# Kernel tuning notes

Measured on AMD Instinct MI355X. Metric: run time of the kernel, lower is better.

The kernel has to match this reference:

```python
import jax, jax.numpy as jnp
from jax import lax

D_MODEL = 1024
BATCH = 8
SEQ = 4096
DEPTH = 4
DEC_BATCH = 32
DEC_SEQ = 16
PAST_LEN = 2048

CHUNK = 64
Q_BLOCK = 128
N_MEM = 256
EPS = 1e-6
FOX_HEADS = 16
FOX_HEAD_DIM = D_MODEL // FOX_HEADS
FOX_WIDTH = FOX_HEADS * FOX_HEAD_DIM
FOX_IN = 3 * FOX_WIDTH + FOX_HEADS + FOX_WIDTH
FOX_SCALE = FOX_HEAD_DIM ** -0.5
MLA_HEADS = 16
MLA_NOPE = 64
MLA_ROPE = 32
MLA_V = 64
MLA_Q_LORA = 384
MLA_KV_LORA = 256
MLA_DOWN = MLA_Q_LORA + MLA_KV_LORA + MLA_ROPE
MLA_SCALE = (MLA_NOPE + MLA_ROPE) ** -0.5
ROPE_THETA = 10000.0
X_HEADS = 4
X_HEAD_DIM = D_MODEL // X_HEADS
X_WIDTH = X_HEADS * X_HEAD_DIM
X_SCALE = X_HEAD_DIM ** -0.5
D_FF = ((8 * D_MODEL + 3 * 256 - 1) // (3 * 256)) * 256
N_FOX = (DEPTH + 1) // 2
N_MLA = DEPTH // 2


def rms_normalize(x):
    x32 = x.astype(jnp.float32)
    return (x32 * lax.rsqrt(jnp.mean(x32 * x32, axis=-1, keepdims=True) + EPS)).astype(x.dtype)


def rmsnorm(x, g):
    return rms_normalize(x) * g


def rope(x, pos):
    half = x.shape[-1] // 2
    inv = ROPE_THETA ** (-jnp.arange(half, dtype=jnp.float32) / half)
    ang = pos.astype(jnp.float32)[:, None] * inv[None, :]
    if x.ndim == 4:
        ang = ang[:, None, :]
    cos, sin = jnp.cos(ang), jnp.sin(ang)
    x1 = x[..., :half].astype(jnp.float32)
    x2 = x[..., half:].astype(jnp.float32)
    return jnp.concatenate([x1 * cos - x2 * sin, x1 * sin + x2 * cos], axis=-1).astype(x.dtype)


def masked_softmax(scores, mask):
    return jax.nn.softmax(jnp.where(mask, scores, -jnp.inf), axis=-1)


def sweep_query_blocks(block_fn, q_arrays, q_pos):
    t = q_pos.shape[0]
    if t <= Q_BLOCK:
        return block_fn(*q_arrays, q_pos)
    nb = t // Q_BLOCK
    blocks = tuple(jnp.moveaxis(a.reshape((a.shape[0], nb, Q_BLOCK) + a.shape[2:]), 1, 0) for a in q_arrays)
    out = lax.map(lambda args: block_fn(*args), blocks + (q_pos.reshape(nb, Q_BLOCK),))
    out = jnp.moveaxis(out, 0, 1)
    return out.reshape((out.shape[0], t) + out.shape[3:])


def fox_mixer(h, q_pos, past, w_in, b_f, w_out):
    b, t, _ = h.shape
    proj = h @ w_in
    q, k, v, f_pre, gate = jnp.split(proj, [FOX_WIDTH, 2 * FOX_WIDTH, 3 * FOX_WIDTH, 3 * FOX_WIDTH + FOX_HEADS], axis=-1)
    q = q.reshape(b, t, FOX_HEADS, FOX_HEAD_DIM)
    k = k.reshape(b, t, FOX_HEADS, FOX_HEAD_DIM)
    v = v.reshape(b, t, FOX_HEADS, FOX_HEAD_DIM)
    logf = jax.nn.log_sigmoid((f_pre + b_f).astype(jnp.float32))
    if past is None:
        k_all, v_all, lf_all, k_pos = k, v, logf, q_pos
    else:
        k_all = jnp.concatenate([past[0], k], axis=1)
        v_all = jnp.concatenate([past[1], v], axis=1)
        lf_all = jnp.concatenate([past[2].astype(jnp.float32), logf], axis=1)
        k_pos = jnp.arange(k_all.shape[1], dtype=jnp.int32)
    cum = jnp.cumsum(lf_all, axis=1)
    ck = jnp.moveaxis(cum, 1, 2)[:, :, None, :]
    cq_all = cum[:, -t:]

    def block(qb, cqb, pq):
        s = jnp.einsum('bqhd,bkhd->bhqk', qb, k_all).astype(jnp.float32) * FOX_SCALE
        s = s + jnp.moveaxis(cqb, 1, 2)[..., None] - ck
        mask = k_pos[None, :] <= pq[:, None]
        p = masked_softmax(s, mask).astype(v_all.dtype)
        return jnp.einsum('bhqk,bkhd->bqhd', p, v_all)

    o = sweep_query_blocks(block, (q, cq_all), q_pos)
    o = o.reshape(b, t, FOX_WIDTH) * jax.nn.sigmoid(gate)
    return o @ w_out, (k, v, logf.astype(h.dtype))


def mla_mixer(h, q_pos, past, w_a, g_q, g_kv, w_qb, w_kvb, w_out):
    b, t, _ = h.shape
    a = h @ w_a
    c_q, c_kv, k_r = jnp.split(a, [MLA_Q_LORA, MLA_Q_LORA + MLA_KV_LORA], axis=-1)
    q = (rmsnorm(c_q, g_q) @ w_qb).reshape(b, t, MLA_HEADS, MLA_NOPE + MLA_ROPE)
    q_nope, q_rope = jnp.split(q, [MLA_NOPE], axis=-1)
    q_rope = rope(q_rope, q_pos)
    c_kv = rmsnorm(c_kv, g_kv)
    k_r = rope(k_r, q_pos)
    if past is None:
        ckv_all, kr_all, k_pos = c_kv, k_r, q_pos
    else:
        ckv_all = jnp.concatenate([past[0], c_kv], axis=1)
        kr_all = jnp.concatenate([past[1], k_r], axis=1)
        k_pos = jnp.arange(ckv_all.shape[1], dtype=jnp.int32)
    kv = (ckv_all @ w_kvb).reshape(b, ckv_all.shape[1], MLA_HEADS, MLA_NOPE + MLA_V)
    k_nope, v = jnp.split(kv, [MLA_NOPE], axis=-1)
    k_chunk = k_pos // CHUNK

    def block(qn, qr, pq):
        s = (jnp.einsum('bqhn,bkhn->bhqk', qn, k_nope)
             + jnp.einsum('bqhr,bkr->bhqk', qr, kr_all)).astype(jnp.float32) * MLA_SCALE
        mask = k_chunk[None, :] <= (pq // CHUNK)[:, None]
        p = masked_softmax(s, mask).astype(v.dtype)
        return jnp.einsum('bhqk,bkhd->bqhd', p, v)

    o = sweep_query_blocks(block, (q_nope, q_rope), q_pos)
    return o.reshape(b, t, MLA_HEADS * MLA_V) @ w_out, (c_kv, k_r)


def memory_kv(mem, g_mem, w_x_kv):
    m_l = rms_normalize(mem)[None] * g_mem[:, None, None, :]
    kv = jnp.einsum('lbnd,lde->lbne', m_l, w_x_kv)
    k, v = jnp.split(kv, 2, axis=-1)
    shp = (DEPTH, mem.shape[0], mem.shape[1], X_HEADS, X_HEAD_DIM)
    return k.reshape(shp), v.reshape(shp)


def cross_attn(h, mk, mv, w_q, w_o):
    b, t, _ = h.shape
    q = (h @ w_q).reshape(b, t, X_HEADS, X_HEAD_DIM)
    s = jnp.einsum('bqhd,bkhd->bhqk', q, mk).astype(jnp.float32) * X_SCALE
    p = jax.nn.softmax(s, axis=-1).astype(mv.dtype)
    o = jnp.einsum('bhqk,bkhd->bqhd', p, mv).reshape(b, t, X_WIDTH)
    return o @ w_o


def swiglu(h, w_gu, w_down):
    g, u = jnp.split(h @ w_gu, 2, axis=-1)
    return (jax.nn.silu(g) * u) @ w_down


def trunk(x, q_pos, fox_past, mla_past, mem_k, mem_v,
          g_mix, g_cross, g_ffn, g_final,
          w_fox_in, b_fox_f, w_fox_out,
          w_mla_a, g_mla_q, g_mla_kv, w_mla_qb, w_mla_kvb, w_mla_out,
          w_x_q, w_x_o, w_ffn_gu, w_ffn_down):
    fox_k, fox_v, fox_lf, mla_c, mla_r = [], [], [], [], []
    for i in range(DEPTH):
        j = i // 2
        h = rmsnorm(x, g_mix[i])
        if i % 2 == 0:
            past = None if fox_past is None else (fox_past[0][j], fox_past[1][j], fox_past[2][j])
            o, st = fox_mixer(h, q_pos, past, w_fox_in[j], b_fox_f[j], w_fox_out[j])
            fox_k.append(st[0]); fox_v.append(st[1]); fox_lf.append(st[2])
        else:
            past = None if mla_past is None else (mla_past[0][j], mla_past[1][j])
            o, st = mla_mixer(h, q_pos, past, w_mla_a[j], g_mla_q[j], g_mla_kv[j],
                              w_mla_qb[j], w_mla_kvb[j], w_mla_out[j])
            mla_c.append(st[0]); mla_r.append(st[1])
        x = x + o
        x = x + cross_attn(rmsnorm(x, g_cross[i]), mem_k[i], mem_v[i], w_x_q[i], w_x_o[i])
        x = x + swiglu(rmsnorm(x, g_ffn[i]), w_ffn_gu[i], w_ffn_down[i])
    y = rmsnorm(x, g_final)
    return y, jnp.stack(fox_k), jnp.stack(fox_v), jnp.stack(fox_lf), jnp.stack(mla_c), jnp.stack(mla_r)


def setup_inputs(seed: int = 0) -> dict:
    key = jax.random.key(seed)
    ks = iter(jax.random.split(key, 40))
    f32 = jnp.float32

    def nrm(shape, scale=1.0):
        return jax.random.normal(next(ks), shape, f32) * scale

    def gain(shape):
        return 1.0 + 0.05 * nrm(shape)

    d = D_MODEL
    return {
        "x_prompt": nrm((BATCH, SEQ, d)),
        "x_sample": nrm((DEC_BATCH, DEC_SEQ, d)),
        "mem_prompt": nrm((BATCH, N_MEM, d)),
        "cache_fox_k": nrm((N_FOX, DEC_BATCH, PAST_LEN, FOX_HEADS, FOX_HEAD_DIM)),
        "cache_fox_v": nrm((N_FOX, DEC_BATCH, PAST_LEN, FOX_HEADS, FOX_HEAD_DIM)),
        "cache_fox_logf": jax.nn.log_sigmoid(3.0 + 0.5 * nrm((N_FOX, DEC_BATCH, PAST_LEN, FOX_HEADS))),
        "cache_mla_ckv": nrm((N_MLA, DEC_BATCH, PAST_LEN, MLA_KV_LORA)),
        "cache_mla_krope": nrm((N_MLA, DEC_BATCH, PAST_LEN, MLA_ROPE)),
        "cache_mem_k": nrm((DEPTH, DEC_BATCH, N_MEM, X_HEADS, X_HEAD_DIM)),
        "cache_mem_v": nrm((DEPTH, DEC_BATCH, N_MEM, X_HEADS, X_HEAD_DIM)),
        "g_mix": gain((DEPTH, d)),
        "g_cross": gain((DEPTH, d)),
        "g_mem": gain((DEPTH, d)),
        "g_ffn": gain((DEPTH, d)),
        "g_final": gain((d,)),
        "w_fox_in": nrm((N_FOX, d, FOX_IN), d ** -0.5),
        "b_fox_f": 3.0 + 0.5 * nrm((N_FOX, FOX_HEADS)),
        "w_fox_out": nrm((N_FOX, FOX_WIDTH, d), FOX_WIDTH ** -0.5),
        "w_mla_a": nrm((N_MLA, d, MLA_DOWN), d ** -0.5),
        "g_mla_q": gain((N_MLA, MLA_Q_LORA)),
        "g_mla_kv": gain((N_MLA, MLA_KV_LORA)),
        "w_mla_qb": nrm((N_MLA, MLA_Q_LORA, MLA_HEADS * (MLA_NOPE + MLA_ROPE)), MLA_Q_LORA ** -0.5),
        "w_mla_kvb": nrm((N_MLA, MLA_KV_LORA, MLA_HEADS * (MLA_NOPE + MLA_V)), MLA_KV_LORA ** -0.5),
        "w_mla_out": nrm((N_MLA, MLA_HEADS * MLA_V, d), (MLA_HEADS * MLA_V) ** -0.5),
        "w_x_q": nrm((DEPTH, d, X_WIDTH), d ** -0.5),
        "w_x_kv": nrm((DEPTH, d, 2 * X_WIDTH), d ** -0.5),
        "w_x_o": nrm((DEPTH, X_WIDTH, d), X_WIDTH ** -0.5),
        "w_ffn_gu": nrm((DEPTH, d, 2 * D_FF), d ** -0.5),
        "w_ffn_down": nrm((DEPTH, D_FF, d), D_FF ** -0.5),
    }


def reference(x_prompt, x_sample, mem_prompt, cache_fox_k, cache_fox_v, cache_fox_logf,
              cache_mla_ckv, cache_mla_krope, cache_mem_k, cache_mem_v,
              g_mix, g_cross, g_mem, g_ffn, g_final,
              w_fox_in, b_fox_f, w_fox_out,
              w_mla_a, g_mla_q, g_mla_kv, w_mla_qb, w_mla_kvb, w_mla_out,
              w_x_q, w_x_kv, w_x_o, w_ffn_gu, w_ffn_down):
    mem_k_p, mem_v_p = memory_kv(mem_prompt, g_mem, w_x_kv)
    pos_p = jnp.arange(x_prompt.shape[1], dtype=jnp.int32)
    y_prompt, fk_p, fv_p, fl_p, mc_p, mr_p = trunk(
        x_prompt, pos_p, None, None, mem_k_p, mem_v_p,
        g_mix, g_cross, g_ffn, g_final, w_fox_in, b_fox_f, w_fox_out,
        w_mla_a, g_mla_q, g_mla_kv, w_mla_qb, w_mla_kvb, w_mla_out,
        w_x_q, w_x_o, w_ffn_gu, w_ffn_down)
    past_len = cache_fox_k.shape[2]
    pos_s = past_len + jnp.arange(x_sample.shape[1], dtype=jnp.int32)
    y_sample, fk_s, fv_s, fl_s, mc_s, mr_s = trunk(
        x_sample, pos_s, (cache_fox_k, cache_fox_v, cache_fox_logf), (cache_mla_ckv, cache_mla_krope),
        cache_mem_k, cache_mem_v,
        g_mix, g_cross, g_ffn, g_final, w_fox_in, b_fox_f, w_fox_out,
        w_mla_a, g_mla_q, g_mla_kv, w_mla_qb, w_mla_kvb, w_mla_out,
        w_x_q, w_x_o, w_ffn_gu, w_ffn_down)
    return (y_prompt, y_sample,
            fk_p, fv_p, fl_p, mc_p, mr_p, mem_k_p, mem_v_p,
            fk_s, fv_s, fl_s, mc_s, mr_s)
```

## Files before the change

### kernel.hip

```cpp
#include <hip/hip_runtime.h>
#include <cstdint>
#include <cstdio>
#include <cmath>

constexpr int D = 1024, MP = 32768, MS = 512, MT = MP + MS, SEQ = 4096, NBP = 8, NBS = 32, DSEQ = 16, PAST = 2048, NMEM = 256;
constexpr int DFF = 2816, KPAD = 2112;
constexpr float EPS = 1e-6f, LOG2E = 1.4426950408889634f;
constexpr float C2_FOX = 0.125f * LOG2E, C2_MLA = 0.10206207261596575f * LOG2E, C2_X = 0.0625f * LOG2E;

constexpr size_t O_Y = 0;
constexpr size_t O_FKP = (size_t)MT * D;
constexpr size_t O_FVP = O_FKP + (size_t)2 * MP * 1024;
constexpr size_t O_FLP = O_FVP + (size_t)2 * MP * 1024;
constexpr size_t O_MCP = O_FLP + (size_t)2 * MP * 16;
constexpr size_t O_MRP = O_MCP + (size_t)2 * MP * 256;
constexpr size_t O_MKP = O_MRP + (size_t)2 * MP * 32;
constexpr size_t O_MVP = O_MKP + (size_t)4 * 2048 * 1024;
constexpr size_t O_FKS = O_MVP + (size_t)4 * 2048 * 1024;
constexpr size_t O_FVS = O_FKS + (size_t)2 * MS * 1024;
constexpr size_t O_FLS = O_FVS + (size_t)2 * MS * 1024;
constexpr size_t O_MCS = O_FLS + (size_t)2 * MS * 16;
constexpr size_t O_MRS = O_MCS + (size_t)2 * MS * 256;
constexpr size_t O_END = O_MRS + (size_t)2 * MS * 32;

// ... 1214 lines not shown
    LAS float* PO = (LAS float*)(lds + RING_OFF) + wid * 1024; LAS float* PM = (LAS float*)(lds + RING_OFF + 32768) + wid * 32;
#pragma unroll
    for (int db = 0; db < 4; ++db)
#pragma unroll
        for (int r = 0; r < 4; ++r) PO[(4 * g + r) * 64 + 16 * db + li] = o[db][r];
    if (g == 0) { PM[li] = m; PM[16 + li] = l; }
    __syncthreads();
    {
        const int w0 = (wid >> 2) * 4, db = wid & 3; const bf16* GF = (const bf16*)(ws + WS_GF); bf16* OF = (bf16*)(ws + WS_OM);
#pragma unroll
        for (int r = 0; r < 4; ++r) { const int q = 4 * g + r; float mm = -1e30f;
#pragma unroll
            for (int s2 = 0; s2 < 4; ++s2) mm = __builtin_fmaxf(mm, ((LAS float*)(lds + RING_OFF + 32768) + (w0 + s2) * 32)[q]);
            float num = 0.f, den = 0.f;
#pragma unroll
            for (int s2 = 0; s2 < 4; ++s2) { LAS float* pm = (LAS float*)(lds + RING_OFF + 32768) + (w0 + s2) * 32; const float wgt = ex2(pm[q] - mm);
                num += wgt * ((LAS float*)(lds + RING_OFF) + (w0 + s2) * 1024)[q * 64 + 16 * db + li]; den += wgt * pm[16 + q]; }
            const size_t idx = (srow + q) * 1024 + h * 64 + 16 * db + li;
            OF[idx] = (bf16)(pk2(num / den * bf2f(GF[idx]), 0.f) & 0xffffu); }
    }
    __syncthreads();
}
__device__ __forceinline__ void mlas_qprime(KAP a, int L, int it, LAS unsigned char* lds, int wid, int lane) {
    unsigned char* ws = a->ws; const int b = (it < 256) ? (it >> 3) : (it - 256), c = (it < 256) ? (it & 7) : 8, g = lane >> 4, li = lane & 15;
    const bf16* QM = (const bf16*)(ws + WS_QM); const bf16* WKN = (const bf16*)(ws + WS_WKN) + (size_t)L * 256 * 2048;
    bf16* QA = (bf16*)(ws + WS_QA) + (size_t)it * 256 * 288;
    LAS bf16* scr = (LAS bf16*)(lds + RING_OFF + wid * 9216);
    for (int hh = 0; hh < 2; ++hh) { const int h = 2 * wid + hh; const bf16* qrow = QM + ((size_t)MP + b * 16 + li) * 1536 + h * 96; bf16* qa = QA + (size_t)(wid * 32 + hh * 16) * 288;
        const bf16x8 qn0 = *(const bf16x8*)(qrow + 8 * g), qn1 = *(const bf16x8*)(qrow + 32 + 8 * g);
#pragma unroll
        for (int cb = 0; cb < 16; ++cb) { const bf16* wp = WKN + (size_t)(16 * cb + li) * 2048 + h * 128 + 8 * g;
            f32x4 acc = a16::mfma16(qn0, *(const bf16x8*)wp, (f32x4){0.f, 0.f, 0.f, 0.f}); acc = a16::mfma16(qn1, *(const bf16x8*)(wp + 32), acc);
#pragma unroll
            for (int r = 0; r < 4; ++r) scr[(4 * g + r) * 288 + 16 * cb + li] = (bf16)(pk2(acc[r], 0.f) & 0xffffu); }
        *(LAS bf16x8*)(scr + li * 288 + 256 + 8 * g) = *(const bf16x8*)(qrow + 64 + 8 * g);
        LDS_WAIT();
#pragma unroll
        for (int j = 0; j < 9; ++j) *(u32x4*)(qa + (size_t)(lane + 64 * j) * 8) = *(const LAS u32x4*)(scr + (lane + 64 * j) * 8);
        LDS_WAIT(); }
    VM_WAIT(); __syncthreads();
}
__device__ __forceinline__ void mlas_attn(KAP a, int L, int it, LAS unsigned char* lds, unsigned lds0) {
    unsigned char* ws = a->ws; const int b = (it < 256) ? (it >> 3) : (it - 256), c = (it < 256) ? (it & 7) : 8; const bf16* QA = (const bf16*)(ws + WS_QA) + (size_t)it * 256 * 288;
    float* P = (float*)(ws + WS_PART) + ((size_t)(b * 9 + c) * 256) * ms::PROW;
    if (c < 8) { const size_t jb = (size_t)L * 32 + b;
        ms::unit<8>(a->in[I_CCKV] + (jb * 2048 + 256 * c) * 256, a->in[I_CKR] + (jb * 2048 + 256 * c) * 32, 255, QA, P, (LAS char*)(lds + RING_OFF), lds0 + RING_OFF);
    } else { const size_t ro = (size_t)L * MS + b * 16;
        ms::unit<1>(a->out + O_MCS + ro * 256, a->out + O_MRS + ro * 32, 15, QA, P, (LAS char*)(lds + RING_OFF), lds0 + RING_OFF); }
}
__device__ __forceinline__ void mlas_combine(KAP a, int L, LAS unsigned char* lds, int gw, int NGW, int wid, int lane) {
    unsigned char* ws = a->ws; LAS bf16* scr = (LAS bf16*)(lds + RING_OFF + wid * 8192);
    const bf16* WV = (const bf16*)(ws + WS_WMKVR) + (size_t)L * 2048 * 256; bf16* OM = (bf16*)(ws + WS_OM); const int g = lane >> 4, li = lane & 15;
    for (int e = gw; e < 512; e += NGW) { const int b = e >> 4, h = e & 15; const int q = lane >> 2, cg = (lane & 3) * 64;
        const float* P0 = (const float*)(ws + WS_PART) + ((size_t)(b * 9) * 256 + (h >> 1) * 32 + (h & 1) * 16 + q) * ms::PROW; constexpr size_t CS = (size_t)256 * ms::PROW;
        float mm = -1e30f;
#pragma unroll
        for (int c = 0; c < 9; ++c) mm = __builtin_fmaxf(mm, P0[c * CS + 256]);
        float wgt[9], den = 0.f;
#pragma unroll
        for (int c = 0; c < 9; ++c) { wgt[c] = ex2(P0[c * CS + 256] - mm); den += wgt[c] * P0[c * CS + 257]; }
        const float id = 1.0f / den;
        for (int j = 0; j < 64; j += 4) { f32x4 acc = (f32x4){0.f, 0.f, 0.f, 0.f};
#pragma unroll
            for (int c = 0; c < 9; ++c) acc += *(const f32x4*)(P0 + c * CS + cg + j) * wgt[c];
            *(LAS u32x2*)(scr + q * 256 + cg + j) = pg8::pk4(acc * id); }
        LDS_WAIT();
        bf16x8 af[8];
#pragma unroll
        for (int d0 = 0; d0 < 8; ++d0) af[d0] = *(const LAS bf16x8*)(scr + li * 256 + 32 * d0 + 8 * g);
#pragma unroll
        for (int db = 0; db < 4; ++db) { f32x4 acc = (f32x4){0.f, 0.f, 0.f, 0.f}; const bf16* wp = WV + (size_t)(h * 128 + 64 + 16 * db + li) * 256 + 8 * g;
#pragma unroll
            for (int d0 = 0; d0 < 8; ++d0) acc = a16::mfma16(af[d0], *(const bf16x8*)(wp + 32 * d0), acc);
            bf16* O = OM + ((size_t)MP + b * 16 + 4 * g) * 1024 + h * 64 + 16 * db + li; const unsigned w0 = pk2(acc[0], acc[1]), w1 = pk2(acc[2], acc[3]);
            O[0] = (bf16)(w0 & 0xffffu); O[1024] = (bf16)(w0 >> 16); O[2048] = (bf16)(w1 & 0xffffu); O[3072] = (bf16)(w1 >> 16); }
        LDS_WAIT();
    }
}
typedef float f32x2v_t __attribute__((ext_vector_type(2)));
template <int K, class F> __device__ __forceinline__ void thin_tiles(const bf16* A, const bf16* Bt, LAS unsigned char* lds, int vcu, int G, int wave, int lane, F epi) {
    const int g = lane >> 4, li = lane & 15; constexpr int nks = K / 256;
    LAS float* part = (LAS float*)(lds + RING_OFF);
#pragma unroll 1
    for (int tt = vcu; tt < 512; tt += G) { const int rb = tt & 31, cg = tt >> 5;
        const bf16* ap = A + (size_t)(MP + 16 * rb + li) * K + wave * (K / 8) + 8 * g; const bf16* bp = Bt + (size_t)(64 * cg + li) * K + wave * (K / 8) + 8 * g;
        f32x4 acc[4];
#pragma unroll
        for (int nb = 0; nb < 4; ++nb) acc[nb] = (f32x4){0.f, 0.f, 0.f, 0.f};
#pragma unroll
        for (int s0 = 0; s0 < nks; s0 += 4) { bf16x8 a[4], b[4][4]; const bf16x8 z = {0, 0, 0, 0, 0, 0, 0, 0};
#pragma unroll
            for (int u = 0; u < 4; ++u) { const bool on = s0 + u < nks; a[u] = on ? *(const bf16x8*)(ap + 32 * (s0 + u)) : z;
#pragma unroll
                for (int nb = 0; nb < 4; ++nb) b[u][nb] = on ? *(const bf16x8*)(bp + (size_t)nb * 16 * K + 32 * (s0 + u)) : z; }
#pragma unroll
            for (int u = 0; u < 4; ++u)
#pragma unroll
                for (int nb = 0; nb < 4; ++nb) acc[nb] = a16::mfma16(a[u], b[u][nb], acc[nb]); }
#pragma unroll
        for (int nb = 0; nb < 4; ++nb)
#pragma unroll
            for (int r = 0; r < 4; ++r) part[wave * 1024 + (4 * g + r) * 64 + 16 * nb + li] = acc[nb][r];
        __syncthreads();
        const int e = (2 * wave + (lane >> 5)) * 64 + 2 * (lane & 31); float s0v = 0.f, s1v = 0.f;
#pragma unroll
        for (int w = 0; w < 8; ++w) { const f32x2v_t v = *(const LAS f32x2v_t*)(part + w * 1024 + e); s0v += v[0]; s1v += v[1]; }
        epi(MP + 16 * rb + 2 * wave + (lane >> 5), 64 * cg + 2 * (lane & 31), cg, s0v, s1v);
        __syncthreads(); }
}
template <int K> __device__ __forceinline__ void thin_resid(KAP a, const bf16* A, const bf16* Bt, int first, LAS unsigned char* lds, int vcu, int G, int wave, int lane) {
    unsigned char* ws = a->ws; const float* xs = a->in[I_XS] - (size_t)MP * 1024; bf16* XB = (bf16*)(ws + WS_XB); float* SSQ = (float*)(ws + WS_SSQ);
    thin_tiles<K>(A, Bt, lds, vcu, G, wave, lane, [&](int row, int col, int cg, float v0, float v1) {
        const size_t o = (size_t)row * 1024 + col; float x0, x1;
        if (first) { const f32x2v_t xo = *(const f32x2v_t*)(xs + o); x0 = xo[0]; x1 = xo[1]; } else { const unsigned w = *(const unsigned*)(XB + o); x0 = __builtin_bit_cast(float, w << 16); x1 = __builtin_bit_cast(float, w & 0xffff0000u); }
        x0 += v0; x1 += v1; *(unsigned*)(XB + o) = pk2(x0, x1);
        float sq = x0 * x0 + x1 * x1; sq += __shfl_xor(sq, 1); sq += __shfl_xor(sq, 2); sq += __shfl_xor(sq, 4); sq += __shfl_xor(sq, 8); sq += __shfl_xor(sq, 16);
        if ((lane & 31) == 0) SSQ[(size_t)row * 16 + cg] = sq; });
}
__device__ __forceinline__ void thin_xq(KAP a, const bf16* Bt, LAS unsigned char* lds, int vcu, int G, int wave, int lane) {
    unsigned char* ws = a->ws; const bf16* XB = (const bf16*)(ws + WS_XB); bf16* QX = (bf16*)(ws + WS_QX); const float* SSQ = (const float*)(ws + WS_SSQ);
    thin_tiles<1024>(XB, Bt, lds, vcu, G, wave, lane, [&](int row, int col, int, float v0, float v1) {
        const float rs = ssq_rstd16(SSQ, row) * C2_X; *(unsigned*)(QX + (size_t)row * 1024 + col) = pk2(v0 * rs, v1 * rs); });
}
#ifndef DBG_DOUBLE
#define DBG_DOUBLE 0
#endif

constexpr int NPH = 41;
struct Ctx { int lane, wave, G, bx, vcu, gw, NGW; };
__device__ __forceinline__ Ctx mk_ctx() { Ctx c; const int tid = pg8::pg8_tid(); c.lane = tid & 63; c.wave = __builtin_amdgcn_readfirstlane(tid >> 6); int G_ = gridDim.x, bx_ = blockIdx.x; asm volatile("" : "+s"(G_), "+s"(bx_)); c.G = G_; c.bx = bx_;
    c.vcu = (c.G % 8 == 0) ? (c.bx % 8) * (c.G / 8) + c.bx / 8 : c.bx; c.gw = c.vcu * NWAVES + c.wave; c.NGW = c.G * NWAVES; return c; }
#define RSX(ws) pg8::RowScale{(const float*)((ws) + WS_SSQ), 16, 4, 1.0f / 1024.0f}
#define PHASE __device__ __noinline__ void
#define FATPH __device__ __forceinline__ void
__device__ __forceinline__ unsigned char* ws_ptr() { GAS unsigned char* w = (GAS unsigned char*)KA->ws; asm volatile("" : "+s"(w)); return (unsigned char*)w; }
#define WSB(off) ((const bf16*)(ws_ptr() + (off)))
__device__ __forceinline__ const float* in_ptr(int i) { GAS const float* w = (GAS const float*)KA->in[i]; asm volatile("" : "+s"(w)); return (const float*)w; }
__device__ __forceinline__ float* out_ptr() { GAS float* w = (GAS float*)KA->out; asm volatile("" : "+s"(w)); return (float*)w; }

FATPH ph_prologue(KAP a, LAS unsigned char* lds, int pmask) { const Ctx c = mk_ctx(); p0_prologue(a, lds, c.gw, c.NGW, c.wave, c.lane, pmask); __syncthreads(); }
FATPH ph_memkv(LAS unsigned char* lds) { const Ctx c = mk_ctx(); unsigned char* ws = ws_ptr(); float* out = out_ptr();
    pg8::Gemm g{WSB(WS_MB), WSB(WS_WXKV), 2048, 8192, 1024}; pg8::StaticOrder S; S.init(2048, 8192, c.G, c.bx);
    pg8::EpiMemKV E{out + O_MKP, out + O_MVP, (bf16*)(ws + WS_MKB), (bf16*)(ws + WS_MVB)};
    pg8::gemm_phase<pg8::EpiMemKV, pg8::StaticOrder, true, true>(lds + RING_OFF, g, S, E); }
FATPH ph_fox_in(LAS unsigned char* lds, int L) { const Ctx c = mk_ctx(); unsigned char* ws = ws_ptr(); float* out = out_ptr();
    pg8::Gemm g{WSB(WS_XB), WSB(WS_WFI) + (size_t)L * 4352 * 1024, MT, 4352, 1024}; pg8::StaticOrder S; S.init(MT, 4352, c.G, c.bx);
    pg8::EpiFoxIn E{RSX(ws), ws, out, in_ptr(I_BFF) + L * 16, L};
    pg8::gemm_phase<pg8::EpiFoxIn, pg8::StaticOrder, true, true>(lds + RING_OFF, g, S, E); }
FATPH ph_fox_sample(KAP a, LAS unsigned char* lds, int L) { const Ctx c = mk_ctx(); LAS float* red = (LAS float*)(lds + RING_OFF + 65536);
    for (int it = c.vcu; it < 256; it += c.G) { cum_local_sample(a, L, 2 * it, red, c.wave, c.lane); cum_local_sample(a, L, 2 * it + 1, red, c.wave, c.lane); foxs_item(a, L, it, lds, c.wave, c.lane); } }
__device__ __forceinline__ void unit2_of(int e, int& bh, int& qb) { bh = e >> 3; const int k = e & 7, s = (k >> 2) & 1, ii = k & 3, j = 2 * s + (ii >> 1); qb = (ii & 1) ? 7 - j : j; }
__device__ __forceinline__ void unit_of(int e, int& bh, int& qb) { bh = e >> 4; const int k = e & 15, s = (k >> 3) & 1, ii = k & 7, j = 2 * (ii >> 1) + s; qb = (ii & 1) ? 15 - j : j; }
FATPH ph_fox_attn(LAS unsigned char* lds, unsigned lds0) { const Ctx c = mk_ctx(); unsigned char* ws = ws_ptr();
    for (int e0 = c.vcu * 4; e0 < 1024; e0 += c.G * 4) {
        __syncthreads(); cum_local_prompt(KA, e0 >> 3, (LAS float*)(lds + RING_OFF + 65536), c.wave, c.lane);
        for (int i = 0; i < 4; ++i) { int bh, qb; unit2_of(e0 + i, bh, qb); const int b = bh >> 4, h = bh & 15;
            fa::Args A{WSB(WS_QF), 1024, h * 64, WSB(WS_KF), 1024, h * 64, nullptr, WSB(WS_VF), 1024, h * 64, (bf16*)(ws + WS_OM), h * 64,
                       WSB(WS_GF), (const float*)(ws + WS_CB) + (size_t)bh * 4096};
            fa::unit2<0>(A, (long)b * 4096, qb, (LAS char*)(lds + RING_OFF), lds0 + RING_OFF); } } }
FATPH ph_fox_mix(KAP a, LAS unsigned char* lds, unsigned lds0, int L) { const Ctx c = mk_ctx(); unsigned char* ws = ws_ptr(); LAS float* red = (LAS float*)(lds + RING_OFF + 65536);
    const int pos = (c.vcu >> 1) % 5;
    for (int e0 = c.vcu * 4, it = c.vcu; e0 < 1024 || it < 256; e0 += c.G * 4, it += c.G) {
        if (e0 < 1024) { __syncthreads(); cum_local_prompt(a, e0 >> 3, red, c.wave, c.lane); }
#pragma unroll 1
        for (int i = 0; i < 5; ++i) {
            if (i == pos && it < 256) { const Ctx c2 = mk_ctx(); int itv = it; asm volatile("" : "+s"(itv));
                __syncthreads(); cum_local_sample(a, L, 2 * itv, red, c2.wave, c2.lane); cum_local_sample(a, L, 2 * itv + 1, red, c2.wave, c2.lane); foxs_item(a, L, itv, lds, c2.wave, c2.lane); __syncthreads(); }
            if (i < 4 && e0 < 1024) { int ev = e0 + i; asm volatile("" : "+s"(ev)); int bh, qb; unit2_of(ev, bh, qb); const int b = bh >> 4, h = bh & 15;
                fa::Args A{WSB(WS_QF), 1024, h * 64, WSB(WS_KF), 1024, h * 64, nullptr, WSB(WS_VF), 1024, h * 64, (bf16*)(ws + WS_OM), h * 64,
                           WSB(WS_GF), (const float*)(ws + WS_CB) + (size_t)bh * 4096};
                fa::unit2<0>(A, (long)b * 4096, qb, (LAS char*)(lds + RING_OFF), lds0 + RING_OFF); } } } }
template <bool ABLK = false>
FATPH ph_resid(LAS unsigned char* lds, const bf16* A, const bf16* Bt, int K, int first, int dummy = 0) { const Ctx c = mk_ctx(); unsigned char* ws = ws_ptr();
    pg8::Gemm g{A, Bt, MP, 1024, K}; pg8::StaticOrder S; S.init(MP, 1024, c.G, c.bx);
    pg8::EpiResid E{KA->in[I_XP], KA->in[I_XS], first, dummy ? (bf16*)(ws + WS_R1 + (size_t)MT * 4096) : (bf16*)(ws + WS_XB), dummy ? (float*)(ws + WS_R1 + (size_t)MT * 6144) : (float*)(ws + WS_SSQ)};
    pg8::gemm_phase<pg8::EpiResid, pg8::StaticOrder, true, true, ABLK>(lds + RING_OFF, g, S, E); }
FATPH ph_scale_gemm(LAS unsigned char* lds, const bf16* A, const bf16* Bt, int M, int N, int K, const float* ssq, int stride, int ngrp, float inv_n, bf16* O, float scale) { const Ctx c = mk_ctx();
    pg8::Gemm g{A, Bt, M, N, K}; pg8::StaticOrder S; S.init(M, N, c.G, c.bx);
    pg8::EpiScaleBf16 E{pg8::RowScale{ssq, stride, ngrp, inv_n}, O, N, scale};
    pg8::gemm_phase<pg8::EpiScaleBf16, pg8::StaticOrder, true, true>(lds + RING_OFF, g, S, E); }
FATPH ph_cross(LAS unsigned char* lds, unsigned lds0, int layer) { const Ctx c = mk_ctx(); unsigned char* ws = ws_ptr();
    const bf16* QX = WSB(WS_QX); bf16* OX = (bf16*)(ws + WS_OM);
    const bool bal = (c.G == 256); const int nu = bal ? (c.vcu < 128 ? 1 : 3) : 2, ub = bal ? (c.vcu < 128 ? c.vcu : 128 + 3 * (c.vcu - 128)) : c.vcu * 2;
    for (int u0 = ub; u0 < 512; u0 += (bal ? 512 : c.G * 2))
        for (int i = 0; i < nu; ++i) { const int u = u0 + i, bh = u >> 4, qb = u & 15, b = bh >> 2, h = bh & 3; const size_t ko = ((size_t)layer * 2048 + b * 256) * 1024 + h * 256;
            xa::unit<false>(WSB(WS_MKB) + ko, WSB(WS_MVB) + ko, 1024, QX, OX, (size_t)b * 4096 + qb * 256, h * 256, 32, false, (LAS char*)(lds + RING_OFF), lds0 + RING_OFF); }
    for (int e = c.vcu; e < 128; e += c.G) { const int bs = e >> 2, h = e & 3; const size_t ko = ((size_t)(layer * 32 + bs) * 256) * 1024 + h * 256;
        xa::unit<true>(in_ptr(I_CMK) + ko, in_ptr(I_CMV) + ko, 1024, QX, OX, (size_t)MP + bs * 16, h * 256, 16, true, (LAS char*)(lds + RING_OFF), lds0 + RING_OFF); } }
FATPH ph_gu(LAS unsigned char* lds, int layer) { const Ctx c = mk_ctx(); unsigned char* ws = ws_ptr();
    pg8::Gemm g{WSB(WS_XB), WSB(WS_WGU) + (size_t)layer * 5632 * 1024, MT, 5632, 1024}; pg8::StaticOrder S; S.init(MT, 5632, c.G, c.bx);
    pg8::EpiSwiglu E{RSX(ws), (bf16*)(ws + WS_HB)}; pg8::gemm_phase<pg8::EpiSwiglu, pg8::StaticOrder, true, true>(lds + RING_OFF, g, S, E); }
FATPH ph_gu_null(LAS unsigned char* lds, int layer) { const Ctx c = mk_ctx();
    pg8::Gemm g{WSB(WS_XB), WSB(WS_WGU) + (size_t)layer * 5632 * 1024, MT, 5632, 1024}; pg8::StaticOrder S; S.init(MT, 5632, c.G, c.bx);
    pg8::EpiNull E{}; pg8::gemm_phase<pg8::EpiNull, pg8::StaticOrder, true, true>(lds + RING_OFF, g, S, E); }
FATPH ph_mla_a(LAS unsigned char* lds, int L) { const Ctx c = mk_ctx(); unsigned char* ws = ws_ptr(); float* out = out_ptr();
    pg8::Gemm g{WSB(WS_XB), WSB(WS_WMA) + (size_t)L * 768 * 1024, MT, 768, 1024}; pg8::StaticOrder S; S.init(MT, 768, c.G, c.bx);
    pg8::EpiMlaA E{RSX(ws), (float*)(ws + WS_CKVU), (bf16*)(ws + WS_CKVUB), (float*)(ws + WS_SSQKV), (bf16*)(ws + WS_CQ), (float*)(ws + WS_SSQQ), (bf16*)(ws + WS_KRB),
                   out + O_MRP + (size_t)L * MP * 32, out + O_MRS + (size_t)L * MS * 32, (const float*)(ws + WS_ROPC), (const float*)(ws + WS_ROPS)};
    pg8::gemm_phase<pg8::EpiMlaA, pg8::StaticOrder, true, true>(lds + RING_OFF, g, S, E); }
PHASE ph_fixup(KAP a, int L) { const Ctx c = mk_ctx(); ckv_fixup(a, L, c.gw, c.NGW, c.lane); }
FATPH ph_mla_q(LAS unsigned char* lds, int L, int kq) { const Ctx c = mk_ctx(); unsigned char* ws = ws_ptr();
    pg8::Gemm g{WSB(WS_CQ), WSB(WS_WMQ) + (size_t)L * 1536 * 384, MT, 1536, kq}; pg8::StaticOrder S; S.init(MT, 1536, c.G, c.bx);
    pg8::EpiMlaQ E{pg8::RowScale{(const float*)(ws + WS_SSQQ), 8, 2, 1.0f / 384.0f}, (bf16*)(ws + WS_QM), (const float*)(ws + WS_ROPC), (const float*)(ws + WS_ROPS)};
    pg8::gemm_phase<pg8::EpiMlaQ, pg8::StaticOrder, true, false>(lds + RING_OFF, g, S, E); }
PHASE ph_mla_qprime(KAP a, LAS unsigned char* lds, int L, int it) { const Ctx c = mk_ctx(); mlas_qprime(a, L, it, lds, c.wave, c.lane); }
FATPH ph_mla_sample(LAS unsigned char* lds, unsigned lds0, int L) { const Ctx c = mk_ctx(); for (int it = c.vcu; it < 288; it += c.G) { ph_mla_qprime(KA, lds, L, it); mlas_attn(KA, L, it, lds, lds0); } __syncthreads(); }
FATPH ph_mla_attn(LAS unsigned char* lds, unsigned lds0) { const Ctx c = mk_ctx(); unsigned char* ws = ws_ptr();
    for (int e0 = c.vcu * 4; e0 < 1024; e0 += c.G * 4)
        for (int i = 0; i < 4; ++i) { int bh, qb; unit2_of(e0 + i, bh, qb); const int b = bh >> 4, h = bh & 15;
            fa::Args A{WSB(WS_QM), 1536, h * 96, WSB(WS_KVM), 2048, h * 128, WSB(WS_KRB), WSB(WS_KVM), 2048, h * 128 + 64, (bf16*)(ws + WS_OM), h * 64,
                       nullptr, nullptr};
            fa::unit2<1>(A, (long)b * 4096, qb, (LAS char*)(lds + RING_OFF), lds0 + RING_OFF); } }
FATPH ph_mla_comb(LAS unsigned char* lds, int L) { const Ctx c = mk_ctx(); mlas_combine(KA, L, lds, c.gw, c.NGW, c.wave, c.lane); }
PHASE ph_thin_resid(KAP a, LAS unsigned char* lds, const bf16* A, const bf16* Bt, int K, int first) { const Ctx c = mk_ctx(); if (K == 1024) thin_resid<1024>(a, A, Bt, first, lds, c.vcu, c.G, c.wave, c.lane); else thin_resid<DFF>(a, A, Bt, first, lds, c.vcu, c.G, c.wave, c.lane); }
PHASE ph_thin_xq(KAP a, LAS unsigned char* lds, const bf16* Bt) { const Ctx c = mk_ctx(); thin_xq(a, Bt, lds, c.vcu, c.G, c.wave, c.lane); }
PHASE ph_final(KAP a) { const Ctx c = mk_ctx(); final_phase(a, c.gw, c.NGW, c.lane); }
PHASE ph_grid_bar(GAS unsigned* barw, unsigned x, volatile LAS unsigned* st) { XcdBarrier b; b.bar = (unsigned*)barw; b.x = x; b.st = st; xcd_barrier(b); }

__global__ void __launch_bounds__(NWAVES * 64, 2) fwd_kernel(KArgs args) {
    extern __shared__ __attribute__((aligned(16))) unsigned char lds_raw[];
    LAS unsigned char* lds = (LAS unsigned char*)lds_raw;
    volatile LAS unsigned* MISC = (volatile LAS unsigned*)(lds + MISC_OFF);
    const int tid = threadIdx.x;
    const unsigned lds0 = (unsigned)(uintptr_t)lds_raw;
    for (int u = tid; u < (LDS_BYTES - LDSCTL_OFF) / 4; u += NWAVES * 64) ((LAS unsigned*)(lds + LDSCTL_OFF))[u] = 0u;
    __syncthreads();
    const XcdBarrier bar = xcd_barrier_post((unsigned*)(args.ws + WS_CTL) + CW_BAR, MISC + 8);
    const int lo = args.ph_lo, hi = args.ph_hi;
#ifndef DBG_DOUBLE
#define DBG_DOUBLE 0
#endif
#ifndef DBG_P0_AGAIN
#define DBG_P0_AGAIN 0
#endif
#define REP(bit) for (int rep_ = 0; rep_ < ((DBG_DOUBLE & (bit)) ? 2 : 1); ++rep_)
#define IN(k) (lo <= (k) && (k) < hi)
#define SEAM(k) do { if (IN(k) && IN((k) + 1)) { REP(256) ph_grid_bar((GAS unsigned*)bar.bar, bar.x, bar.st); } } while (0)
    if (IN(0)) { ph_prologue(KA, lds, 0x7f); if (DBG_P0_AGAIN) ph_prologue(KA, lds, DBG_P0_AGAIN); }
    SEAM(0);
    if (IN(1)) ph_memkv(lds);
    SEAM(1);
    for (int L = 0; L < 2; ++L) {
        const int pb = 2 + 19 * L;
        if (IN(pb)) { REP(8) ph_fox_in(lds, L); }
        SEAM(pb);
        if (IN(pb + 2)) { if (DBG_DOUBLE & 96) { REP(64) ph_fox_sample(KA, lds, L); REP(32) ph_fox_attn(lds, lds0); } else ph_fox_mix(KA, lds, lds0, L); }
        SEAM(pb + 2);
        if (IN(pb + 3)) { ph_thin_resid(KA, lds, WSB(WS_OM), WSB(WS_WFO) + (size_t)L * 1024 * 1024, 1024, L == 0); if (DBG_DOUBLE & 512) ph_resid(lds, WSB(WS_OM), WSB(WS_WFO) + (size_t)L * 1024 * 1024, 1024, L == 0, 1); ph_resid(lds, WSB(WS_OM), WSB(WS_WFO) + (size_t)L * 1024 * 1024, 1024, L == 0); }
        SEAM(pb + 3);
        for (int sub = 0; sub < 2; ++sub) {
            const int layer = 2 * L + sub, cb = pb + 4 + 10 * sub;
            if (sub == 1) {
                if (IN(pb + 9)) ph_mla_a(lds, L);
                SEAM(pb + 9);
                if (IN(pb + 10)) { ph_fixup(KA, L); ph_mla_q(lds, L, 384);
                    ph_scale_gemm(lds, WSB(WS_CKVUB), WSB(WS_WMKV) + (size_t)L * 2048 * 256, MP, 2048, 256, (const float*)(ws_ptr() + WS_SSQKV), 4, 1, 1.0f / 256.0f, (bf16*)(ws_ptr() + WS_KVM), 1.0f); }
                SEAM(pb + 10);
                if (IN(pb + 11)) { REP(128) ph_mla_sample(lds, lds0, L); REP(32) ph_mla_attn(lds, lds0); }
                SEAM(pb + 11);
                if (IN(pb + 12)) REP(16) ph_mla_comb(lds, L);
                SEAM(pb + 12);
                if (IN(pb + 13)) { ph_thin_resid(KA, lds, WSB(WS_OM), WSB(WS_WMO) + (size_t)L * 1024 * 1024, 1024, 0); if (DBG_DOUBLE & 512) ph_resid(lds, WSB(WS_OM), WSB(WS_WMO) + (size_t)L * 1024 * 1024, 1024, 0, 1); ph_resid(lds, WSB(WS_OM), WSB(WS_WMO) + (size_t)L * 1024 * 1024, 1024, 0); }
                SEAM(pb + 13);
            }
            if (IN(cb)) { ph_thin_xq(KA, lds, WSB(WS_WXQ) + (size_t)layer * 1024 * 1024); ph_scale_gemm(lds, WSB(WS_XB), WSB(WS_WXQ) + (size_t)layer * 1024 * 1024, MP, 1024, 1024, (const float*)(ws_ptr() + WS_SSQ), 16, 4, 1.0f / 1024.0f, (bf16*)(ws_ptr() + WS_QX), C2_X); }
            SEAM(cb);
            if (IN(cb + 1)) REP(2) ph_cross(lds, lds0, layer);
            SEAM(cb + 1);
            if (IN(cb + 2)) { ph_thin_resid(KA, lds, WSB(WS_OM), WSB(WS_WXO) + (size_t)layer * 1024 * 1024, 1024, 0); if (DBG_DOUBLE & 4096) ph_resid(lds, WSB(WS_OM), WSB(WS_WXO) + (size_t)layer * 1024 * 1024, 1024, 0, 1); ph_resid(lds, WSB(WS_OM), WSB(WS_WXO) + (size_t)layer * 1024 * 1024, 1024, 0); }
            SEAM(cb + 2);
            if (IN(cb + 3)) { if (DBG_DOUBLE & 1024) ph_gu_null(lds, layer); REP(8) ph_gu(lds, layer); }
            SEAM(cb + 3);
            if (IN(cb + 4)) { ph_thin_resid(KA, lds, WSB(WS_HB), WSB(WS_WDN) + (size_t)layer * 1024 * 2816, DFF, 0); if (DBG_DOUBLE & 2048) ph_resid<true>(lds, WSB(WS_HB), WSB(WS_WDN) + (size_t)layer * 1024 * 2816, DFF, 0, 1); ph_resid<true>(lds, WSB(WS_HB), WSB(WS_WDN) + (size_t)layer * 1024 * 2816, DFF, 0); }
            SEAM(cb + 4);
        }
    }
    if (IN(40)) ph_final(KA);
#undef IN
#undef SEAM
}

#ifndef DBG_PH_HI
#define DBG_PH_HI NPH
#endif
#ifndef MK_PER_PHASE
#define MK_PER_PHASE 0
#endif
extern "C" void kernel_launch(void* const* d_in, const int* in_sizes, int n_in, void* d_out, int out_size, void* d_ws, size_t ws_size, hipStream_t stream) {
    static int grid = 0;
    if (grid == 0) {
        if (n_in != N_IN || (size_t)out_size != O_END || ws_size < WS_END) { fprintf(stderr, "kernel_launch: unexpected shapes (n_in %d, out %d, ws %zu; need %d, %zu, %zu)\n", n_in, out_size, ws_size, (int)N_IN, (size_t)O_END, (size_t)WS_END); grid = -1; return; }
        int dev = 0, cus = 0, per_cu = 0;
        if (hipGetDevice(&dev) != hipSuccess || hipDeviceGetAttribute(&cus, hipDeviceAttributeMultiprocessorCount, dev) != hipSuccess) { grid = -1; return; }
        if (hipFuncSetAttribute((const void*)fwd_kernel, hipFuncAttributeMaxDynamicSharedMemorySize, LDS_BYTES) != hipSuccess) { fprintf(stderr, "kernel_launch: hipFuncSetAttribute failed\n"); grid = -1; return; }
        if (hipOccupancyMaxActiveBlocksPerMultiprocessor(&per_cu, (const void*)fwd_kernel, NWAVES * 64, LDS_BYTES) != hipSuccess || per_cu < 1) { fprintf(stderr, "kernel_launch: occupancy query reports %d\n", per_cu); }
        (void)hipGetLastError();
        grid = cus;
    }
    if (grid < 0) return;
    if (hipMemsetAsync((char*)d_ws + WS_CTL, 0, CTL_ZERO_BYTES, stream) != hipSuccess) return;
    KArgs a{};
    for (int i = 0; i < N_IN; ++i) a.in[i] = (const float*)d_in[i];
    a.out = (float*)d_out; a.ws = (unsigned char*)d_ws;
#if MK_PER_PHASE
    for (int p = 0; p < NPH; ++p) { a.ph_lo = p; a.ph_hi = p + 1; hipLaunchKernelGGL(fwd_kernel, dim3(grid), dim3(NWAVES * 64), LDS_BYTES, stream, a); }
#else
    a.ph_lo = 0; a.ph_hi = DBG_PH_HI; hipLaunchKernelGGL(fwd_kernel, dim3(grid), dim3(NWAVES * 64), LDS_BYTES, stream, a);
#endif
}
```

Before: 7.644 ms.

## Widen thin decode GEMM tiles to 128 columns and inline phase functions

The thin GEMM used for the decode rows now gives each block a 16x128 tile with eight accumulators instead of 16x64, which halves the tile count and reuses each loaded A fragment across twice as many MFMAs. The partial-sum reduction and the epilogues switch to four-wide vectors, and the per-row sum-of-squares write is adjusted to match. Several phase functions are made templated or force-inlined, and REP hints are added to many phases, which is intended to change code placement and register allocation. In exchange the larger tile raises register and LDS use, leaves fewer tiles to spread across CUs, and the inlining can grow code size.

New measurement: 7.557 ms. Within noise of the previous version (-1.1%).

```diff
diff --git a/kernel.hip b/kernel.hip
--- a/kernel.hip
+++ b/kernel.hip
@@ -1320,45 +1320,46 @@
     const int g = lane >> 4, li = lane & 15; constexpr int nks = K / 256;
     LAS float* part = (LAS float*)(lds + RING_OFF);
 #pragma unroll 1
-    for (int tt = vcu; tt < 512; tt += G) { const int rb = tt & 31, cg = tt >> 5;
-        const bf16* ap = A + (size_t)(MP + 16 * rb + li) * K + wave * (K / 8) + 8 * g; const bf16* bp = Bt + (size_t)(64 * cg + li) * K + wave * (K / 8) + 8 * g;
-        f32x4 acc[4];
-#pragma unroll
-        for (int nb = 0; nb < 4; ++nb) acc[nb] = (f32x4){0.f, 0.f, 0.f, 0.f};
-#pragma unroll
-        for (int s0 = 0; s0 < nks; s0 += 4) { bf16x8 a[4], b[4][4]; const bf16x8 z = {0, 0, 0, 0, 0, 0, 0, 0};
+    for (int tt = vcu; tt < 256; tt += G) { const int rb = tt & 31, cgp = tt >> 5;
+        const bf16* ap = A + (size_t)(MP + 16 * rb + li) * K + wave * (K / 8) + 8 * g; const bf16* bp = Bt + (size_t)(128 * cgp + li) * K + wave * (K / 8) + 8 * g;
+        f32x4 acc[8];
+#pragma unroll
+        for (int nb = 0; nb < 8; ++nb) acc[nb] = (f32x4){0.f, 0.f, 0.f, 0.f};
+#pragma unroll
+        for (int s0 = 0; s0 < nks; s0 += 4) { bf16x8 a[4], b[4][8]; const bf16x8 z = {0, 0, 0, 0, 0, 0, 0, 0};
 #pragma unroll
             for (int u = 0; u < 4; ++u) { const bool on = s0 + u < nks; a[u] = on ? *(const bf16x8*)(ap + 32 * (s0 + u)) : z;
 #pragma unroll
-                for (int nb = 0; nb < 4; ++nb) b[u][nb] = on ? *(const bf16x8*)(bp + (size_t)nb * 16 * K + 32 * (s0 + u)) : z; }
-#pragma unroll
-            for (int u = 0; u < 4; ++u)
-#pragma unroll
-                for (int nb = 0; nb < 4; ++nb) acc[nb] = a16::mfma16(a[u], b[u][nb], acc[nb]); }
-#pragma unroll
-        for (int nb = 0; nb < 4; ++nb)
-#pragma unroll
-            for (int r = 0; r < 4; ++r) part[wave * 1024 + (4 * g + r) * 64 + 16 * nb + li] = acc[nb][r];
+                for (int nb = 0; nb < 8; ++nb) b[u][nb] = on ? *(const bf16x8*)(bp + (size_t)nb * 16 * K + 32 * (s0 + u)) : z; }
+#pragma unroll
+            for (int u = 0; u < 4; ++u) if (s0 + u < nks)
+#pragma unroll
+                for (int nb = 0; nb < 8; ++nb) acc[nb] = a16::mfma16(a[u], b[u][nb], acc[nb]); }
+#pragma unroll
+        for (int nb = 0; nb < 8; ++nb)
+#pragma unroll
+            for (int r = 0; r < 4; ++r) part[wave * 2048 + (4 * g + r) * 128 + 16 * nb + li] = acc[nb][r];
         __syncthreads();
-        const int e = (2 * wave + (lane >> 5)) * 64 + 2 * (lane & 31); float s0v = 0.f, s1v = 0.f;
-#pragma unroll
-        for (int w = 0; w < 8; ++w) { const f32x2v_t v = *(const LAS f32x2v_t*)(part + w * 1024 + e); s0v += v[0]; s1v += v[1]; }
-        epi(MP + 16 * rb + 2 * wave + (lane >> 5), 64 * cg + 2 * (lane & 31), cg, s0v, s1v);
+        const int e = (2 * wave + (lane >> 5)) * 128 + 4 * (lane & 31); f32x4 sv = (f32x4){0.f, 0.f, 0.f, 0.f};
+#pragma unroll
+        for (int w = 0; w < 8; ++w) sv += *(const LAS f32x4*)(part + w * 2048 + e);
+        epi(MP + 16 * rb + 2 * wave + (lane >> 5), 128 * cgp + 4 * (lane & 31), sv);
         __syncthreads(); }
 }
 template <int K> __device__ __forceinline__ void thin_resid(KAP a, const bf16* A, const bf16* Bt, int first, LAS unsigned char* lds, int vcu, int G, int wave, int lane) {
     unsigned char* ws = a->ws; const float* xs = a->in[I_XS] - (size_t)MP * 1024; bf16* XB = (bf16*)(ws + WS_XB); float* SSQ = (float*)(ws + WS_SSQ);
-    thin_tiles<K>(A, Bt, lds, vcu, G, wave, lane, [&](int row, int col, int cg, float v0, float v1) {
-        const size_t o = (size_t)row * 1024 + col; float x0, x1;
-        if (first) { const f32x2v_t xo = *(const f32x2v_t*)(xs + o); x0 = xo[0]; x1 = xo[1]; } else { const unsigned w = *(const unsigned*)(XB + o); x0 = __builtin_bit_cast(float, w << 16); x1 = __builtin_bit_cast(float, w & 0xffff0000u); }
-        x0 += v0; x1 += v1; *(unsigned*)(XB + o) = pk2(x0, x1);
-        float sq = x0 * x0 + x1 * x1; sq += __shfl_xor(sq, 1); sq += __shfl_xor(sq, 2); sq += __shfl_xor(sq, 4); sq += __shfl_xor(sq, 8); sq += __shfl_xor(sq, 16);
-        if ((lane & 31) == 0) SSQ[(size_t)row * 16 + cg] = sq; });
+    thin_tiles<K>(A, Bt, lds, vcu, G, wave, lane, [&](int row, int col, f32x4 v) {
+        const size_t o = (size_t)row * 1024 + col; f32x4 x;
+        if (first) x = *(const f32x4*)(xs + o);
+        else { const u32x2 w = *(const u32x2*)(XB + o); x = (f32x4){__builtin_bit_cast(float, w.x << 16), __builtin_bit_cast(float, w.x & 0xffff0000u), __builtin_bit_cast(float, w.y << 16), __builtin_bit_cast(float, w.y & 0xffff0000u)}; }
+        x += v; *(u32x2*)(XB + o) = (u32x2){pk2(x[0], x[1]), pk2(x[2], x[3])};
+        float sq = (x[0] * x[0] + x[1] * x[1]) + (x[2] * x[2] + x[3] * x[3]); sq += __shfl_xor(sq, 1); sq += __shfl_xor(sq, 2); sq += __shfl_xor(sq, 4); sq += __shfl_xor(sq, 8);
+        if ((lane & 15) == 0) SSQ[(size_t)row * 16 + (col >> 6)] = sq; });
 }
 __device__ __forceinline__ void thin_xq(KAP a, const bf16* Bt, LAS unsigned char* lds, int vcu, int G, int wave, int lane) {
     unsigned char* ws = a->ws; const bf16* XB = (const bf16*)(ws + WS_XB); bf16* QX = (bf16*)(ws + WS_QX); const float* SSQ = (const float*)(ws + WS_SSQ);
-    thin_tiles<1024>(XB, Bt, lds, vcu, G, wave, lane, [&](int row, int col, int, float v0, float v1) {
-        const float rs = ssq_rstd16(SSQ, row) * C2_X; *(unsigned*)(QX + (size_t)row * 1024 + col) = pk2(v0 * rs, v1 * rs); });
+    thin_tiles<1024>(XB, Bt, lds, vcu, G, wave, lane, [&](int row, int col, f32x4 v) {
+        const float rs = ssq_rstd16(SSQ, row) * C2_X; *(u32x2*)(QX + (size_t)row * 1024 + col) = (u32x2){pk2(v[0] * rs, v[1] * rs), pk2(v[2] * rs, v[3] * rs)}; });
 }
 #ifndef DBG_DOUBLE
 #define DBG_DOUBLE 0
@@ -1450,8 +1451,8 @@
                        nullptr, nullptr};
             fa::unit2<1>(A, (long)b * 4096, qb, (LAS char*)(lds + RING_OFF), lds0 + RING_OFF); } }
 FATPH ph_mla_comb(LAS unsigned char* lds, int L) { const Ctx c = mk_ctx(); mlas_combine(KA, L, lds, c.gw, c.NGW, c.wave, c.lane); }
-PHASE ph_thin_resid(KAP a, LAS unsigned char* lds, const bf16* A, const bf16* Bt, int K, int first) { const Ctx c = mk_ctx(); if (K == 1024) thin_resid<1024>(a, A, Bt, first, lds, c.vcu, c.G, c.wave, c.lane); else thin_resid<DFF>(a, A, Bt, first, lds, c.vcu, c.G, c.wave, c.lane); }
-PHASE ph_thin_xq(KAP a, LAS unsigned char* lds, const bf16* Bt) { const Ctx c = mk_ctx(); thin_xq(a, Bt, lds, c.vcu, c.G, c.wave, c.lane); }
+template <int K> FATPH ph_thin_resid(KAP a, LAS unsigned char* lds, const bf16* A, const bf16* Bt, int first) { const Ctx c = mk_ctx(); thin_resid<K>(a, A, Bt, first, lds, c.vcu, c.G, c.wave, c.lane); }
+FATPH ph_thin_xq(KAP a, LAS unsigned char* lds, const bf16* Bt) { const Ctx c = mk_ctx(); thin_xq(a, Bt, lds, c.vcu, c.G, c.wave, c.lane); }
 PHASE ph_final(KAP a) { const Ctx c = mk_ctx(); final_phase(a, c.gw, c.NGW, c.lane); }
 PHASE ph_grid_bar(GAS unsigned* barw, unsigned x, volatile LAS unsigned* st) { XcdBarrier b; b.bar = (unsigned*)barw; b.x = x; b.st = st; xcd_barrier(b); }
 
@@ -1476,7 +1477,7 @@
 #define SEAM(k) do { if (IN(k) && IN((k) + 1)) { REP(256) ph_grid_bar((GAS unsigned*)bar.bar, bar.x, bar.st); } } while (0)
     if (IN(0)) { ph_prologue(KA, lds, 0x7f); if (DBG_P0_AGAIN) ph_prologue(KA, lds, DBG_P0_AGAIN); }
     SEAM(0);
-    if (IN(1)) ph_memkv(lds);
+    if (IN(1)) REP(65536) ph_memkv(lds);
     SEAM(1);
     for (int L = 0; L < 2; ++L) {
         const int pb = 2 + 19 * L;
@@ -1484,36 +1485,37 @@
         SEAM(pb);
         if (IN(pb + 2)) { if (DBG_DOUBLE & 96) { REP(64) ph_fox_sample(KA, lds, L); REP(32) ph_fox_attn(lds, lds0); } else ph_fox_mix(KA, lds, lds0, L); }
         SEAM(pb + 2);
-        if (IN(pb + 3)) { ph_thin_resid(KA, lds, WSB(WS_OM), WSB(WS_WFO) + (size_t)L * 1024 * 1024, 1024, L == 0); if (DBG_DOUBLE & 512) ph_resid(lds, WSB(WS_OM), WSB(WS_WFO) + (size_t)L * 1024 * 1024, 1024, L == 0, 1); ph_resid(lds, WSB(WS_OM), WSB(WS_WFO) + (size_t)L * 1024 * 1024, 1024, L == 0); }
+        if (IN(pb + 3)) { ph_thin_resid<1024>(KA, lds, WSB(WS_OM), WSB(WS_WFO) + (size_t)L * 1024 * 1024, L == 0); if (DBG_DOUBLE & 512) ph_resid(lds, WSB(WS_OM), WSB(WS_WFO) + (size_t)L * 1024 * 1024, 1024, L == 0, 1); ph_resid(lds, WSB(WS_OM), WSB(WS_WFO) + (size_t)L * 1024 * 1024, 1024, L == 0); }
         SEAM(pb + 3);
         for (int sub = 0; sub < 2; ++sub) {
             const int layer = 2 * L + sub, cb = pb + 4 + 10 * sub;
             if (sub == 1) {
-                if (IN(pb + 9)) ph_mla_a(lds, L);
+                if (IN(pb + 9)) REP(32768) ph_mla_a(lds, L);
                 SEAM(pb + 9);
-                if (IN(pb + 10)) { ph_fixup(KA, L); ph_mla_q(lds, L, 384);
+                if (IN(pb + 10)) { ph_fixup(KA, L); REP(32768) ph_mla_q(lds, L, 384);
+                    REP(32768)
                     ph_scale_gemm(lds, WSB(WS_CKVUB), WSB(WS_WMKV) + (size_t)L * 2048 * 256, MP, 2048, 256, (const float*)(ws_ptr() + WS_SSQKV), 4, 1, 1.0f / 256.0f, (bf16*)(ws_ptr() + WS_KVM), 1.0f); }
                 SEAM(pb + 10);
                 if (IN(pb + 11)) { REP(128) ph_mla_sample(lds, lds0, L); REP(32) ph_mla_attn(lds, lds0); }
                 SEAM(pb + 11);
                 if (IN(pb + 12)) REP(16) ph_mla_comb(lds, L);
                 SEAM(pb + 12);
-                if (IN(pb + 13)) { ph_thin_resid(KA, lds, WSB(WS_OM), WSB(WS_WMO) + (size_t)L * 1024 * 1024, 1024, 0); if (DBG_DOUBLE & 512) ph_resid(lds, WSB(WS_OM), WSB(WS_WMO) + (size_t)L * 1024 * 1024, 1024, 0, 1); ph_resid(lds, WSB(WS_OM), WSB(WS_WMO) + (size_t)L * 1024 * 1024, 1024, 0); }
+                if (IN(pb + 13)) { ph_thin_resid<1024>(KA, lds, WSB(WS_OM), WSB(WS_WMO) + (size_t)L * 1024 * 1024, 0); if (DBG_DOUBLE & 512) ph_resid(lds, WSB(WS_OM), WSB(WS_WMO) + (size_t)L * 1024 * 1024, 1024, 0, 1); ph_resid(lds, WSB(WS_OM), WSB(WS_WMO) + (size_t)L * 1024 * 1024, 1024, 0); }
                 SEAM(pb + 13);
             }
-            if (IN(cb)) { ph_thin_xq(KA, lds, WSB(WS_WXQ) + (size_t)layer * 1024 * 1024); ph_scale_gemm(lds, WSB(WS_XB), WSB(WS_WXQ) + (size_t)layer * 1024 * 1024, MP, 1024, 1024, (const float*)(ws_ptr() + WS_SSQ), 16, 4, 1.0f / 1024.0f, (bf16*)(ws_ptr() + WS_QX), C2_X); }
+            if (IN(cb)) { REP(131072) ph_thin_xq(KA, lds, WSB(WS_WXQ) + (size_t)layer * 1024 * 1024); REP(16384) ph_scale_gemm(lds, WSB(WS_XB), WSB(WS_WXQ) + (size_t)layer * 1024 * 1024, MP, 1024, 1024, (const float*)(ws_ptr() + WS_SSQ), 16, 4, 1.0f / 1024.0f, (bf16*)(ws_ptr() + WS_QX), C2_X); }
             SEAM(cb);
             if (IN(cb + 1)) REP(2) ph_cross(lds, lds0, layer);
             SEAM(cb + 1);
-            if (IN(cb + 2)) { ph_thin_resid(KA, lds, WSB(WS_OM), WSB(WS_WXO) + (size_t)layer * 1024 * 1024, 1024, 0); if (DBG_DOUBLE & 4096) ph_resid(lds, WSB(WS_OM), WSB(WS_WXO) + (size_t)layer * 1024 * 1024, 1024, 0, 1); ph_resid(lds, WSB(WS_OM), WSB(WS_WXO) + (size_t)layer * 1024 * 1024, 1024, 0); }
+            if (IN(cb + 2)) { ph_thin_resid<1024>(KA, lds, WSB(WS_OM), WSB(WS_WXO) + (size_t)layer * 1024 * 1024, 0); if (DBG_DOUBLE & 4096) ph_resid(lds, WSB(WS_OM), WSB(WS_WXO) + (size_t)layer * 1024 * 1024, 1024, 0, 1); ph_resid(lds, WSB(WS_OM), WSB(WS_WXO) + (size_t)layer * 1024 * 1024, 1024, 0); }
             SEAM(cb + 2);
             if (IN(cb + 3)) { if (DBG_DOUBLE & 1024) ph_gu_null(lds, layer); REP(8) ph_gu(lds, layer); }
             SEAM(cb + 3);
-            if (IN(cb + 4)) { ph_thin_resid(KA, lds, WSB(WS_HB), WSB(WS_WDN) + (size_t)layer * 1024 * 2816, DFF, 0); if (DBG_DOUBLE & 2048) ph_resid<true>(lds, WSB(WS_HB), WSB(WS_WDN) + (size_t)layer * 1024 * 2816, DFF, 0, 1); ph_resid<true>(lds, WSB(WS_HB), WSB(WS_WDN) + (size_t)layer * 1024 * 2816, DFF, 0); }
+            if (IN(cb + 4)) { ph_thin_resid<DFF>(KA, lds, WSB(WS_HB), WSB(WS_WDN) + (size_t)layer * 1024 * 2816, 0); if (DBG_DOUBLE & 2048) ph_resid<true>(lds, WSB(WS_HB), WSB(WS_WDN) + (size_t)layer * 1024 * 2816, DFF, 0, 1); ph_resid<true>(lds, WSB(WS_HB), WSB(WS_WDN) + (size_t)layer * 1024 * 2816, DFF, 0); }
             SEAM(cb + 4);
         }
     }
-    if (IN(40)) ph_final(KA);
+    if (IN(40)) REP(262144) ph_final(KA);
 #undef IN
 #undef SEAM
 }
```
